# Performance work log

Hardware: AMD Instinct MI355X
Metric: run time of the kernel (lower is better)

The kernel has to match this reference:

```python
"""Two-layer hybrid decoder trunk with parallel head-group token mixing.

Each layer runs a macaron SwiGLU FFN pair around one parallel token-mixing sub-layer:
  x = x + 1/2 * SwiGLU_1(RMSNorm(x))
  h = RMSNorm(x); p = h @ W_in   (one combined projection, columns split among head groups)
    group A (8 ch-groups, 512 ch): Conformer conv module: GLU -> causal depthwise conv(31) -> LayerNorm -> swish
    group B (8 heads, 512 ch):     chunked causal spatial gating: u * (tril(W_s) v_chunk + b), chunks of 128
    group C (16 q heads / 4 kv heads, 1024 ch): sliding-window(128) GQA with per-head sinks, partial rotary
  x = x + concat(A, B, C) @ W_out
  x = x + 1/2 * SwiGLU_2(RMSNorm(x))
Final RMSNorm.

Inputs: x (BATCH, SEQ, D_MODEL) float32, positions (BATCH, SEQ) int32, per-layer weights stacked on a
leading DEPTH axis. Output: (BATCH, SEQ, D_MODEL).
"""
import jax, jax.numpy as jnp
from jax import lax

D_MODEL = 2048
BATCH = 4
SEQ = 4096
DEPTH = 2

D_MIX = D_MODEL
HEAD_DIM = 64
N_Q_HEADS = 16
N_KV_HEADS = 4
GQ = N_Q_HEADS // N_KV_HEADS
WINDOW = 128
ATTN_BLOCK = 128
ROT_DIM = HEAD_DIM // 4
ROPE_THETA = 500000.0
CONV_GROUPS = 8
CONV_CH = CONV_GROUPS * HEAD_DIM
CONV_WIDTH = 31
SGU_HEADS = 8
SGU_CH = SGU_HEADS * HEAD_DIM
SGU_CHUNK = 128
D_FF = 5632
FFN_RESIDUAL_WEIGHT = 0.5
NORM_EPS = 1e-5

Q_END = N_Q_HEADS * HEAD_DIM
K_END = Q_END + N_KV_HEADS * HEAD_DIM
V_END = K_END + N_KV_HEADS * HEAD_DIM
CONV_END = V_END + 2 * CONV_CH
IN_COLS = CONV_END + 2 * SGU_CH


def rms_norm(x, g):
    xf = x.astype(jnp.float32)
    y = xf * lax.rsqrt(jnp.mean(xf * xf, axis=-1, keepdims=True) + NORM_EPS)
    return (y * g.astype(jnp.float32)).astype(x.dtype)


def layer_norm(x, g, b):
    xf = x.astype(jnp.float32)
    mu = jnp.mean(xf, axis=-1, keepdims=True)
    xc = xf - mu
    y = xc * lax.rsqrt(jnp.mean(xc * xc, axis=-1, keepdims=True) + NORM_EPS)
    return (y * g.astype(jnp.float32) + b.astype(jnp.float32)).astype(x.dtype)


def swiglu(h, w_in, w_out):
    gu = h @ w_in
    return (jax.nn.silu(gu[..., :D_FF]) * gu[..., D_FF:]) @ w_out


def rope_tables(positions):
    inv_freq = 1.0 / (ROPE_THETA ** (jnp.arange(0, ROT_DIM, 2, dtype=jnp.float32) / ROT_DIM))
    ang = positions.astype(jnp.float32)[..., None] * inv_freq
    return jnp.cos(ang), jnp.sin(ang)


def apply_partial_rope(t, cos, sin):
    half = ROT_DIM // 2
    t1 = t[..., :half].astype(jnp.float32)
    t2 = t[..., half:ROT_DIM].astype(jnp.float32)
    c = cos[:, :, None, :]
    s = sin[:, :, None, :]
    rot = jnp.concatenate([t1 * c - t2 * s, t2 * c + t1 * s], axis=-1).astype(t.dtype)
    return jnp.concatenate([rot, t[..., ROT_DIM:]], axis=-1)


def sliding_window_attention(q, k, v, sinks):
    B, S = q.shape[0], q.shape[1]
    nb = S // ATTN_BLOCK
    qb = q.reshape(B, nb, ATTN_BLOCK, N_KV_HEADS, GQ, HEAD_DIM)

    def with_prev(t):
        tb = t.reshape(B, nb, ATTN_BLOCK, N_KV_HEADS, HEAD_DIM)
        prev = jnp.concatenate([jnp.zeros_like(tb[:, :1]), tb[:, :-1]], axis=1)
        return jnp.concatenate([prev, tb], axis=2)

    kk, vv = with_prev(k), with_prev(v)
    scores = jnp.einsum('bnqhgd,bnkhd->bnhgqk', qb, kk).astype(jnp.float32) * (HEAD_DIM ** -0.5)
    qi = jnp.arange(ATTN_BLOCK)[:, None]
    kj = jnp.arange(2 * ATTN_BLOCK)[None, :]
    dist = qi + ATTN_BLOCK - kj
    band = (dist >= 0) & (dist < WINDOW)
    kpos = jnp.arange(nb)[:, None, None] * ATTN_BLOCK + kj[None] - ATTN_BLOCK
    mask = band[None] & (kpos >= 0)
    scores = jnp.where(mask[None, :, None, None], scores, jnp.float32(-1e30))
    s = sinks.astype(jnp.float32).reshape(N_KV_HEADS, GQ)[None, None, :, :, None, None]
    m = jnp.maximum(jnp.max(scores, axis=-1, keepdims=True), s)
    p = jnp.exp(scores - m)
    p = p / (jnp.sum(p, axis=-1, keepdims=True) + jnp.exp(s - m))
    out = jnp.einsum('bnhgqk,bnkhd->bnqhgd', p.astype(v.dtype), vv)
    return out.reshape(B, S, N_Q_HEADS * HEAD_DIM)


def conv_module(a, dw_w, dw_b, ln_g, ln_b):
    h = a[..., :CONV_CH] * jax.nn.sigmoid(a[..., CONV_CH:])
    hp = jnp.pad(h, ((0, 0), (CONV_WIDTH - 1, 0), (0, 0)))
    y = lax.conv_general_dilated(hp, dw_w[:, None, :].astype(h.dtype), window_strides=(1,),
                                 padding='VALID', dimension_numbers=('NWC', 'WIO', 'NWC'),
                                 feature_group_count=CONV_CH) + dw_b
    return jax.nn.silu(layer_norm(y, ln_g, ln_b))


def spatial_gating(a, ln_g, ln_b, w_s, b_s):
    B, S = a.shape[0], a.shape[1]
    u = a[..., :SGU_CH]
    v = layer_norm(a[..., SGU_CH:], ln_g, ln_b)
    vb = v.reshape(B, S // SGU_CHUNK, SGU_CHUNK, SGU_HEADS, HEAD_DIM)
    causal = jnp.tril(jnp.ones((SGU_CHUNK, SGU_CHUNK), dtype=bool))
    ws = jnp.where(causal[None], w_s, jnp.zeros_like(w_s))
    mixed = jnp.einsum('hts,bnshd->bnthd', ws, vb) + b_s.T[None, None, :, :, None]
    return u * mixed.reshape(B, S, SGU_CH)


def setup_inputs(seed: int = 0) -> dict:
    key = jax.random.key(seed)
    ks = jax.random.split(key, 24)
    L, D, F = DEPTH, D_MODEL, D_FF
    nrm = lambda k, shape, scale: jax.random.normal(k, shape, jnp.float32) * scale
    gain = lambda k, shape: 1.0 + 0.05 * jax.random.normal(k, shape, jnp.float32)
    x = jax.random.normal(ks[0], (BATCH, SEQ, D), jnp.float32)
    offs = jax.random.randint(ks[1], (BATCH, 1), 0, 1024, dtype=jnp.int32)
    positions = (jnp.arange(SEQ, dtype=jnp.int32)[None, :] + offs).astype(jnp.int32)
    return {
        'x': x,
        'positions': positions,
        'norm_ffn1': gain(ks[2], (L, D)),
        'ffn1_w_in': nrm(ks[3], (L, D, 2 * F), D ** -0.5),
        'ffn1_w_out': nrm(ks[4], (L, F, D), F ** -0.5),
        'norm_mix': gain(ks[5], (L, D)),
        'w_in': nrm(ks[6], (L, D, IN_COLS), D ** -0.5),
        'conv_dw_w': nrm(ks[7], (L, CONV_WIDTH, CONV_CH), CONV_WIDTH ** -0.5),
        'conv_dw_b': nrm(ks[8], (L, CONV_CH), 0.02),
        'conv_ln_g': gain(ks[9], (L, CONV_CH)),
        'conv_ln_b': nrm(ks[10], (L, CONV_CH), 0.02),
        'sgu_ln_g': gain(ks[11], (L, SGU_CH)),
        'sgu_ln_b': nrm(ks[12], (L, SGU_CH), 0.02),
        'sgu_w': nrm(ks[13], (L, SGU_HEADS, SGU_CHUNK, SGU_CHUNK), SGU_CHUNK ** -0.5),
        'sgu_b': 1.0 + 0.1 * jax.random.normal(ks[14], (L, SGU_HEADS, SGU_CHUNK), jnp.float32),
        'attn_sinks': nrm(ks[15], (L, N_Q_HEADS), 0.5),
        'w_out': nrm(ks[16], (L, D_MIX, D), D_MIX ** -0.5),
        'norm_ffn2': gain(ks[17], (L, D)),
        'ffn2_w_in': nrm(ks[18], (L, D, 2 * F), D ** -0.5),
        'ffn2_w_out': nrm(ks[19], (L, F, D), F ** -0.5),
        'final_norm': gain(ks[20], (D,)),
    }


def reference(x, positions, norm_ffn1, ffn1_w_in, ffn1_w_out, norm_mix, w_in, conv_dw_w, conv_dw_b,
              conv_ln_g, conv_ln_b, sgu_ln_g, sgu_ln_b, sgu_w, sgu_b, attn_sinks, w_out,
              norm_ffn2, ffn2_w_in, ffn2_w_out, final_norm):
    B, S = x.shape[0], x.shape[1]
    cos, sin = rope_tables(positions)
    for l in range(DEPTH):
        h = rms_norm(x, norm_ffn1[l])
        x = x + FFN_RESIDUAL_WEIGHT * swiglu(h, ffn1_w_in[l], ffn1_w_out[l])
        h = rms_norm(x, norm_mix[l])
        p = h @ w_in[l]
        q = apply_partial_rope(p[..., :Q_END].reshape(B, S, N_Q_HEADS, HEAD_DIM), cos, sin)
        k = apply_partial_rope(p[..., Q_END:K_END].reshape(B, S, N_KV_HEADS, HEAD_DIM), cos, sin)
        v = p[..., K_END:V_END].reshape(B, S, N_KV_HEADS, HEAD_DIM)
        attn = sliding_window_attention(q, k, v, attn_sinks[l])
        conv = conv_module(p[..., V_END:CONV_END], conv_dw_w[l], conv_dw_b[l],
                           conv_ln_g[l], conv_ln_b[l])
        sgu = spatial_gating(p[..., CONV_END:], sgu_ln_g[l], sgu_ln_b[l],
                             sgu_w[l], sgu_b[l])
        x = x + jnp.concatenate([attn, conv, sgu], axis=-1) @ w_out[l]
        h = rms_norm(x, norm_ffn2[l])
        x = x + FFN_RESIDUAL_WEIGHT * swiglu(h, ffn2_w_in[l], ffn2_w_out[l])
    return rms_norm(x, final_norm)
```

## Files before the change

kernel.hip:

```cpp
#include <hip/hip_runtime.h>
#include <hip/hip_cooperative_groups.h>
#include <cstdio>
#include <cstdint>
namespace cg = cooperative_groups;
namespace pg8 {
#define PG8_LAS __attribute__((address_space(3)))
typedef unsigned short bf16_t;
typedef short bf16x8 __attribute__((ext_vector_type(8)));
typedef float f32x4 __attribute__((ext_vector_type(4)));
typedef unsigned u32x4 __attribute__((ext_vector_type(4)));
constexpr int BM = 256, BK = 64, HALF = 128, HTB = HALF * BK * 2  , STAGE_BYTES = 8 * HTB, NXCD = 8, WGM = 8;

__host__ __device__ __forceinline__ int lds_byte(int r, int c) { const int st = (r >> 4) * 2 + (c >> 5), rr = r & 15, cc = c & 31, ob = rr * 64 + cc * 2; return st * 1024 + (ob ^ (((ob >> 9) & 1) << 5)); }
__host__ __device__ __forceinline__ void stage_rc(int b, int& R, int& C) { const int st = b / 1024, sb = b % 1024, swz = sb ^ (((sb >> 9) & 1) << 5); R = (st >> 1) * 16 + swz / 64; C = (st & 1) * 32 + (swz % 64) / 2; }
__host__ __device__ __forceinline__ int perm32(int rho) { const int n = rho >> 4, i = rho & 15; return 8 * (i >> 2) + 4 * n + (i & 3); }

struct Unit { int pm, pn; };
struct Gemm { const bf16_t* A; const bf16_t* Bt; int M, N, K; };

struct StaticOrder {
    int nM, nN, nwg, G, c;
    __host__ __device__ void init(int M, int N, int G_, int c_) { nM = M / BM; nN = N / BM; nwg = nM * nN; G = G_; c = c_; }
    __host__ __device__ bool next(int i, Unit& u) const {
        const long L = (long)i * G + c; if (L >= nwg) return false;
// ... 105 lines not shown
#pragma unroll
            for (int b = 0; b < 2; ++b)
#pragma unroll
                for (int m = 0; m < 4; ++m)
#pragma unroll
                    for (int n = 0; n < 2; ++n) acc[a][b][m][n] = (f32x4){0.f, 0.f, 0.f, 0.f};
        cur = nxt; cA = nA; cB = nB; ++ui;
        if constexpr (ALIGN_EPI) { if (wr == 1) PG8_BAR; }
    }
    PG8_WAIT_V(0);
    if constexpr (!ALIGN_EPI) { if (wr == 0) PG8_BAR; }
    PG8_BAR;
    if constexpr (Epi::AFTER_DRAIN) { E.fused(acc, cur, wr, wc, fr, fq, lds, wid, lane); S.done(cur); }
#undef PG8_SA
#undef PG8_SB
#undef PG8_STAGE
#undef PG8_LDA
#undef PG8_LDB
#undef PG8_MMA
#undef PG8_WAIT_V
#undef PG8_WAIT_L
#undef PG8_BAR
#undef PG8_SCHED
}
}

#define LAS __attribute__((address_space(3)))
typedef unsigned short bf16;
typedef unsigned v4u __attribute__((ext_vector_type(4)));
typedef unsigned v2u __attribute__((ext_vector_type(2)));
typedef float f32x4 __attribute__((ext_vector_type(4)));
typedef short bf16x8 __attribute__((ext_vector_type(8)));
typedef LAS unsigned char* ldsp;

constexpr int M = 16384, D = 2048, FF = 5632, NFF = 2 * FF, NIN = 3584, PW = 3072, SEQ = 4096;
constexpr float EPS = 1e-5f, LOG2E = 1.4426950408889634f;
constexpr int NTHREADS = 512, NWAVES = 8;
constexpr int LDS_BYTES = 147456;

constexpr size_t MiB = 1u << 20;
constexpr size_t WS_SS = 1 * MiB;
constexpr size_t WS_CS = 2 * MiB;
constexpr size_t WS_W = 4 * MiB;
constexpr size_t WL_F1I = 0, WL_F1O = 44 * MiB, WL_IN = 66 * MiB, WL_OUT = 80 * MiB, WL_F2I = 88 * MiB, WL_F2O = 132 * MiB, WL_SIZE = 154 * MiB;
constexpr size_t WS_XB = WS_W + 2 * WL_SIZE;
constexpr size_t WS_ACT = WS_XB + 64 * MiB;
constexpr size_t WS_P = WS_ACT, WS_MX = WS_ACT + 96 * MiB;
constexpr size_t WS_END = WS_ACT + 176 * MiB;

__device__ __forceinline__ float bflo(unsigned u) { return __uint_as_float(u << 16); }
__device__ __forceinline__ float bfhi(unsigned u) { return __uint_as_float(u & 0xffff0000u); }
__device__ __forceinline__ unsigned pk(float lo, float hi) { return pg8::cvt_pk_bf16(lo, hi); }
__device__ __forceinline__ float wave_sum(float v) {
#pragma unroll
    for (int o = 1; o < 64; o <<= 1) v += __shfl_xor(v, o);
    return v;
}
__device__ __forceinline__ float fast_sigmoid(float x) { return __builtin_amdgcn_rcpf(1.0f + __builtin_amdgcn_exp2f(-x * LOG2E)); }

struct EpiSwiGLU {
    static constexpr bool PERM = true, AFTER_DRAIN = false;
    bf16* O; const float* ss;
    __device__ __forceinline__ void operator()(const f32x4 (&acc)[2][2][4][2], const pg8::Unit& u, int wr, int wc, int fr, int fq) const {
        const int row0 = u.pm * 256 + wr * 64 + fr, col0 = u.pn * 128 + wc * 32 + 8 * fq;
#pragma unroll
        for (int ai = 0; ai < 2; ++ai)
#pragma unroll
            for (int m = 0; m < 4; ++m) {
                const int row = row0 + ai * 128 + m * 16;
                const float r = rsqrtf(ss[row] * (1.0f / D) + EPS);
                float o[8];
#pragma unroll
                for (int n = 0; n < 2; ++n)
#pragma unroll
                    for (int i = 0; i < 4; ++i) { const float g = acc[ai][0][m][n][i] * r, uu = acc[ai][1][m][n][i] * r; o[4 * n + i] = g * fast_sigmoid(g) * uu; }
                v4u w; w.x = pk(o[0], o[1]); w.y = pk(o[2], o[3]); w.z = pk(o[4], o[5]); w.w = pk(o[6], o[7]);
                *(v4u*)(O + (size_t)row * FF + col0) = w;
                if (m & 1) asm volatile("" ::: "memory");
            }
    }
};
struct EpiResid {
    static constexpr bool PERM = true, AFTER_DRAIN = false;
    const float* base; float* out; bf16* xb; float* ss_out; float scale;
    __device__ __forceinline__ void operator()(const f32x4 (&acc)[2][2][4][2], const pg8::Unit& u, int wr, int wc, int fr, int fq) const {
        const int row0 = u.pm * 256 + wr * 64 + fr, col0 = u.pn * 256 + wc * 32 + 8 * fq;
#pragma unroll
        for (int ai = 0; ai < 2; ++ai)
#pragma unroll
            for (int m = 0; m < 4; ++m) {
                const int row = row0 + ai * 128 + m * 16; float sq = 0.f;
#pragma unroll
                for (int bj = 0; bj < 2; ++bj) {
                    const size_t off = (size_t)row * D + col0 + bj * 128;
                    const f32x4 b0 = *(const f32x4*)(base + off), b1 = *(const f32x4*)(base + off + 4);
                    const f32x4 x0 = b0 + acc[ai][bj][m][0] * scale, x1 = b1 + acc[ai][bj][m][1] * scale;
                    *(f32x4*)(out + off) = x0; *(f32x4*)(out + off + 4) = x1;
                    v4u w; w.x = pk(x0[0], x0[1]); w.y = pk(x0[2], x0[3]); w.z = pk(x1[0], x1[1]); w.w = pk(x1[2], x1[3]);
                    *(v4u*)(xb + off) = w;
                    sq += (x0[0] * x0[0] + x0[1] * x0[1]) + (x0[2] * x0[2] + x0[3] * x0[3]) + (x1[0] * x1[0] + x1[1] * x1[1]) + (x1[2] * x1[2] + x1[3] * x1[3]);
                }
                sq += __shfl_xor(sq, 16); sq += __shfl_xor(sq, 32);
                if (fq == 0) unsafeAtomicAdd(ss_out + row, sq);
                asm volatile("" ::: "memory");
            }
    }
};
struct EpiMixIn {
    static constexpr bool PERM = true, AFTER_DRAIN = false;
// ... 64 lines not shown
struct Args {
    const float* x; const int* pos;
    const float *norm_ffn1, *ffn1_w_in, *ffn1_w_out, *norm_mix, *w_in, *conv_dw_w, *conv_dw_b, *conv_ln_g, *conv_ln_b, *sgu_ln_g, *sgu_ln_b, *sgu_w, *sgu_b, *attn_sinks, *w_out,
        *norm_ffn2, *ffn2_w_in, *ffn2_w_out, *final_norm;
    float* out; unsigned char* ws;
};

__device__ __forceinline__ void prologue(const Args& a, ldsp lds, int gw, int NGW, int lane, int wave) {
    LAS float* scr = (LAS float*)(lds + wave * 16384);
    constexpr int I_FI = (D / 64) * (NFF / 32), I_FO = (FF / 64) * (D / 32), I_IN = (D / 64) * (NIN / 32), I_OUT = (D / 64) * (D / 32);
    constexpr int I_LAYER = 2 * I_FI + 2 * I_FO + I_IN + I_OUT;
    for (int it = gw; it < 2 * I_LAYER; it += NGW) {
        const int l = it / I_LAYER; int r = it % I_LAYER;
        unsigned char* wl = a.ws + WS_W + (size_t)l * WL_SIZE;
        if (r < I_FI) { convert_matrix(a.ffn1_w_in + (size_t)l * D * NFF, D, NFF, a.norm_ffn1 + l * D, (bf16*)(wl + WL_F1I), 1, r, scr, lane); continue; } r -= I_FI;
        if (r < I_FI) { convert_matrix(a.ffn2_w_in + (size_t)l * D * NFF, D, NFF, a.norm_ffn2 + l * D, (bf16*)(wl + WL_F2I), 1, r, scr, lane); continue; } r -= I_FI;
        if (r < I_IN) { convert_matrix(a.w_in + (size_t)l * D * NIN, D, NIN, a.norm_mix + l * D, (bf16*)(wl + WL_IN), 2, r, scr, lane); continue; } r -= I_IN;
        if (r < I_FO) { convert_matrix(a.ffn1_w_out + (size_t)l * FF * D, FF, D, nullptr, (bf16*)(wl + WL_F1O), 0, r, scr, lane); continue; } r -= I_FO;
        if (r < I_FO) { convert_matrix(a.ffn2_w_out + (size_t)l * FF * D, FF, D, nullptr, (bf16*)(wl + WL_F2O), 0, r, scr, lane); continue; } r -= I_FO;
        convert_matrix(a.w_out + (size_t)l * D * D, D, D, nullptr, (bf16*)(wl + WL_OUT), 0, r, scr, lane);
    }
}

__device__ __forceinline__ void prologue_rows(const Args& a, int gw, int NGW, int lane, int gtid, int NGT) {
    bf16* XB = (bf16*)(a.ws + WS_XB); float* ss0 = (float*)(a.ws + WS_SS);
    for (int m = gw; m < M; m += NGW) {
        const f32x4* xr = (const f32x4*)(a.x + (size_t)m * D) + lane; v2u* o8 = (v2u*)(XB + (size_t)m * D) + lane; float s = 0.f;
#pragma unroll
        for (int j = 0; j < 8; ++j) { const f32x4 v = xr[64 * j]; s += (v[0] * v[0] + v[1] * v[1]) + (v[2] * v[2] + v[3] * v[3]); v2u w; w.x = pk(v[0], v[1]); w.y = pk(v[2], v[3]); o8[64 * j] = w; }
        s = wave_sum(s);
        if (lane == 0) ss0[m] = s;
    }
    for (int i = gtid; i < 6 * M; i += NGT) ss0[M + i] = 0.f;
    float* cs = (float*)(a.ws + WS_CS);
    for (int i = gtid; i < M * 8; i += NGT) {
        const int m = i >> 3, f = i & 7;
        const float invf[8] = {1.0f, 0.193922758102417f, 0.03760603070259094f, 0.00729266507551074f, 0.001414213445968926f, 0.00027424818836152554f, 5.318296462064609e-05f, 1.0313385246263351e-05f};
        float fr_ = invf[0];
#pragma unroll
        for (int k = 1; k < 8; ++k) fr_ = (f == k) ? invf[k] : fr_;
        const float ang = (float)a.pos[m] * fr_;
        double t = (double)ang * 0.15915494309189533577; t -= __builtin_rint(t);
        const float tf = (float)t;
        cs[(size_t)m * 16 + f] = __builtin_amdgcn_cosf(tf); cs[(size_t)m * 16 + 8 + f] = __builtin_amdgcn_sinf(tf);
    }
}

#define MFMA16(a, b, c) __builtin_amdgcn_mfma_f32_16x16x32_bf16(a, b, c, 0, 0, 0)

__device__ __forceinline__ void attn_unit(ldsp lds, const bf16* P, bf16* MX, const float* sinks, int b, int n, int g, int tid) {
    const int lane = tid & 63, wid = tid >> 6, fr = lane & 15, fq = lane >> 4;
    ldsp Kl = lds; ldsp Vl = lds + 36864;
    const int tok0 = b * SEQ + n * 128;
#pragma unroll
    for (int i = 0; i < 4; ++i) {
        const int p = tid + 512 * i, key = p >> 3, ch = p & 7;
        v4u kv = {0u, 0u, 0u, 0u}, vv = {0u, 0u, 0u, 0u};
        if (n > 0 || key >= 128) { const bf16* src = P + (size_t)(tok0 - 128 + key) * PW + 64 * g + 8 * ch; kv = *(const v4u*)(src + 1024); vv = *(const v4u*)(src + 1280); }
        *(LAS v4u*)(Kl + key * 144 + ch * 16) = kv;
#pragma unroll
        for (int j = 0; j < 8; ++j) { const unsigned e = (vv[j >> 1] >> (16 * (j & 1))) & 0xffffu; *(LAS unsigned short*)(Vl + (8 * ch + j) * 528 + key * 2) = (unsigned short)e; }
    }
    __syncthreads();
    const int hq = 4 * g + (wid >> 1), half = wid & 1;
    const float sink = sinks[hq];
    for (int mt = 0; mt < 4; ++mt) {
        const int mp = 4 * half + mt;
        const bf16* qrow = P + (size_t)(tok0 + 16 * mp + fr) * PW + 64 * hq + 8 * fq;
        const bf16x8 q0 = *(const bf16x8*)qrow, q1 = *(const bf16x8*)(qrow + 32);
        f32x4 s[9];
#pragma unroll
        for (int kt = 0; kt < 9; ++kt) {
            ldsp kp = Kl + (16 * (mp + kt) + fr) * 144 + fq * 16;
            const bf16x8 k0 = *(const LAS bf16x8*)kp, k1 = *(const LAS bf16x8*)(kp + 64);
            f32x4 z = {0.f, 0.f, 0.f, 0.f};
            z = MFMA16(k0, q0, z); z = MFMA16(k1, q1, z); s[kt] = z;
        }
#pragma unroll
        for (int i = 0; i < 4; ++i) { if (!(4 * fq + i > fr)) s[0][i] = -1e30f; if (!(4 * fq + i <= fr)) s[8][i] = -1e30f; }
        if (n == 0) {
#pragma unroll
            for (int kt = 0; kt < 8; ++kt) if (mp + kt < 8) s[kt] = (f32x4){-1e30f, -1e30f, -1e30f, -1e30f};
        }
        float mx = sink;
#pragma unroll
        for (int kt = 0; kt < 9; ++kt) mx = fmaxf(mx, fmaxf(fmaxf(s[kt][0], s[kt][1]), fmaxf(s[kt][2], s[kt][3])));
        mx = fmaxf(mx, __shfl_xor(mx, 16)); mx = fmaxf(mx, __shfl_xor(mx, 32));
        float sum = 0.f;
#pragma unroll
        for (int kt = 0; kt < 9; ++kt)
#pragma unroll
            for (int i = 0; i < 4; ++i) { const float p = __builtin_amdgcn_exp2f((s[kt][i] - mx) * LOG2E); s[kt][i] = p; sum += p; }
        sum += __shfl_xor(sum, 16); sum += __shfl_xor(sum, 32);
        sum += __builtin_amdgcn_exp2f((sink - mx) * LOG2E);
        const float inv = 1.0f / sum;
        f32x4 o[4];
#pragma unroll
        for (int nd = 0; nd < 4; ++nd) o[nd] = (f32x4){0.f, 0.f, 0.f, 0.f};
#pragma unroll
        for (int sp = 0; sp < 5; ++sp) {
            const int tA = mp + 2 * sp, tB = (sp < 4) ? tA + 1 : tA;
            v4u pw; pw.x = pk(s[2 * sp][0], s[2 * sp][1]); pw.y = pk(s[2 * sp][2], s[2 * sp][3]);
            const int iB = (sp < 4) ? 2 * sp + 1 : 8;
            if (sp < 4) { pw.z = pk(s[iB][0], s[iB][1]); pw.w = pk(s[iB][2], s[iB][3]); } else { pw.z = 0u; pw.w = 0u; }
            const bf16x8 pf = __builtin_bit_cast(bf16x8, pw);
#pragma unroll
            for (int nd = 0; nd < 4; ++nd) {
                ldsp vr = Vl + (16 * nd + fr) * 528 + 8 * fq;
                v4u vw; const v2u va = *(const LAS v2u*)(vr + 32 * tA), vb = *(const LAS v2u*)(vr + 32 * tB);
                vw.x = va.x; vw.y = va.y; vw.z = vb.x; vw.w = vb.y;
                o[nd] = MFMA16(__builtin_bit_cast(bf16x8, vw), pf, o[nd]);
            }
        }
        bf16* orow = MX + (size_t)(tok0 + 16 * mp + fr) * D + 64 * hq + 4 * fq;
#pragma unroll
        for (int nd = 0; nd < 4; ++nd) { v2u w; w.x = pk(o[nd][0] * inv, o[nd][1] * inv); w.y = pk(o[nd][2] * inv, o[nd][3] * inv); *(v2u*)(orow + 16 * nd) = w; }
    }
    __syncthreads();
}

__device__ __forceinline__ void conv_unit(ldsp lds, const bf16* P, bf16* MX, const float* dw_w, const float* dw_b, const float* ln_g, const float* ln_b, int cu, int tid) {
    const int lane = tid & 63, wid = tid >> 6;
    const int tok0 = 64 * cu, s0 = tok0 & (SEQ - 1);
    for (int p = tid; p < 94 * 64; p += NTHREADS) {
        const int r = p >> 6, c = p & 63; v4u v = {0u, 0u, 0u, 0u};
        if (s0 - 30 + r >= 0) v = *(const v4u*)(P + (size_t)(tok0 - 30 + r) * PW + 1536 + 8 * c);
        *(LAS v4u*)(lds + r * 1040 + c * 16) = v;
    }
    __syncthreads();
    const int c0 = 8 * lane;
    float acc[8][8];
#pragma unroll
    for (int t = 0; t < 8; ++t)
#pragma unroll
        for (int c = 0; c < 8; ++c) acc[t][c] = 0.f;
#pragma unroll 1
    for (int j = 0; j < 31; ++j) {
        const f32x4 w0 = *(const f32x4*)(dw_w + j * 512 + c0), w1 = *(const f32x4*)(dw_w + j * 512 + c0 + 4);
#pragma unroll
        for (int t = 0; t < 8; ++t) {
            const v4u hv = *(const LAS v4u*)(lds + (8 * wid + t + j) * 1040 + lane * 16);
            acc[t][0] += bflo(hv.x) * w0[0]; acc[t][1] += bfhi(hv.x) * w0[1]; acc[t][2] += bflo(hv.y) * w0[2]; acc[t][3] += bfhi(hv.y) * w0[3];
            acc[t][4] += bflo(hv.z) * w1[0]; acc[t][5] += bfhi(hv.z) * w1[1]; acc[t][6] += bflo(hv.w) * w1[2]; acc[t][7] += bfhi(hv.w) * w1[3];
        }
    }
    const f32x4 bb0 = *(const f32x4*)(dw_b + c0), bb1 = *(const f32x4*)(dw_b + c0 + 4), g0 = *(const f32x4*)(ln_g + c0), g1 = *(const f32x4*)(ln_g + c0 + 4), e0 = *(const f32x4*)(ln_b + c0), e1 = *(const f32x4*)(ln_b + c0 + 4);
#pragma unroll
    for (int t = 0; t < 8; ++t) {
        float y[8]; float s = 0.f;
#pragma unroll
        for (int c = 0; c < 8; ++c) { y[c] = acc[t][c] + (c < 4 ? bb0[c & 3] : bb1[c & 3]); s += y[c]; }
        const float mean = wave_sum(s) * (1.0f / 512.0f); float q = 0.f;
#pragma unroll
        for (int c = 0; c < 8; ++c) { y[c] -= mean; q += y[c] * y[c]; }
        const float rstd = rsqrtf(wave_sum(q) * (1.0f / 512.0f) + EPS);
#pragma unroll
        for (int c = 0; c < 8; ++c) { const float yn = y[c] * rstd * (c < 4 ? g0[c & 3] : g1[c & 3]) + (c < 4 ? e0[c & 3] : e1[c & 3]); y[c] = yn * fast_sigmoid(yn); }
        v4u w; w.x = pk(y[0], y[1]); w.y = pk(y[2], y[3]); w.z = pk(y[4], y[5]); w.w = pk(y[6], y[7]);
        *(v4u*)(MX + (size_t)(tok0 + 8 * wid + t) * D + 1024 + c0) = w;
    }
    __syncthreads();
}

__device__ __forceinline__ void sgu_unit(ldsp lds, const bf16* P, bf16* MX, const float* ln_g, const float* ln_b, const float* w_s, const float* b_s, int ck, int hf, int tid) {
    const int lane = tid & 63, wid = tid >> 6, fr = lane & 15, fq = lane >> 4;
    const int tok0 = 128 * ck, c0 = 8 * lane;
    {
        const f32x4 g0 = *(const f32x4*)(ln_g + c0), g1 = *(const f32x4*)(ln_g + c0 + 4), e0 = *(const f32x4*)(ln_b + c0), e1 = *(const f32x4*)(ln_b + c0 + 4);
#pragma unroll 2
        for (int i = 0; i < 16; ++i) {
            const int sidx = 16 * wid + i;
            const v4u raw = *(const v4u*)(P + (size_t)(tok0 + sidx) * PW + 2560 + c0);
            float v[8] = {bflo(raw.x), bfhi(raw.x), bflo(raw.y), bfhi(raw.y), bflo(raw.z), bfhi(raw.z), bflo(raw.w), bfhi(raw.w)};
            float s = 0.f;
#pragma unroll
            for (int c = 0; c < 8; ++c) s += v[c];
            const float mean = wave_sum(s) * (1.0f / 512.0f); float q = 0.f;
#pragma unroll
            for (int c = 0; c < 8; ++c) { v[c] -= mean; q += v[c] * v[c]; }
            const float rstd = rsqrtf(wave_sum(q) * (1.0f / 512.0f) + EPS);
            if ((lane >> 5) == hf) {
#pragma unroll
                for (int c = 0; c < 8; ++c) { const float vn = v[c] * rstd * (c < 4 ? g0[c & 3] : g1[c & 3]) + (c < 4 ? e0[c & 3] : e1[c & 3]);
                    *(LAS unsigned short*)(lds + ((c0 & 255) + c) * 272 + 2 * sidx) = (unsigned short)(pk(vn, 0.f) & 0xffffu); }
            }
        }
    }
    __syncthreads();
    const int hl = wid >> 1, hh = 4 * hf + hl, th = wid & 1;
    for (int m = 0; m < 4; ++m) {
        const int t0 = 64 * th + 16 * m, t = t0 + fr;
        f32x4 acc[4];
#pragma unroll
        for (int nd = 0; nd < 4; ++nd) acc[nd] = (f32x4){0.f, 0.f, 0.f, 0.f};
        const float* wrow = w_s + ((size_t)hh * 128 + t) * 128;
        const int nks = (t0 + 15) / 32 + 1;
        for (int ks = 0; ks < nks; ++ks) {
            const int sb = 32 * ks + 8 * fq;
            f32x4 wa = *(const f32x4*)(wrow + sb), wb = *(const f32x4*)(wrow + sb + 4);
#pragma unroll
            for (int i = 0; i < 4; ++i) { wa[i] = (sb + i <= t) ? wa[i] : 0.f; wb[i] = (sb + 4 + i <= t) ? wb[i] : 0.f; }
            v4u ww; ww.x = pk(wa[0], wa[1]); ww.y = pk(wa[2], wa[3]); ww.z = pk(wb[0], wb[1]); ww.w = pk(wb[2], wb[3]);
            const bf16x8 wf = __builtin_bit_cast(bf16x8, ww);
#pragma unroll
            for (int nd = 0; nd < 4; ++nd) {
                const bf16x8 vf = *(const LAS bf16x8*)(lds + (64 * hl + 16 * nd + fr) * 272 + 64 * ks + 16 * fq);
                acc[nd] = MFMA16(vf, wf, acc[nd]);
            }
        }
        const float bias = b_s[hh * 128 + t];
#pragma unroll
        for (int nd = 0; nd < 4; ++nd) {
            const int ch = 64 * hh + 16 * nd + 4 * fq;
            const v2u uu = *(const v2u*)(P + (size_t)(tok0 + t) * PW + 2048 + ch);
            v2u w; w.x = pk((acc[nd][0] + bias) * bflo(uu.x), (acc[nd][1] + bias) * bfhi(uu.x)); w.y = pk((acc[nd][2] + bias) * bflo(uu.y), (acc[nd][3] + bias) * bfhi(uu.y));
            *(v2u*)(MX + (size_t)(tok0 + t) * D + 1536 + ch) = w;
        }
    }
    __syncthreads();
}

#define XB_TMO      128
#define XB_XCNT(j)  (256  + 64 * (j))
#define XB_XSUB(j)  (1280 + 64 * (j))
#define XB_XGEN(j)  (2304 + 64 * (j))
#define XB_TOP      3328
#define XB_TOPGEN   3392
#define XCD_BAR_WORDS 3456
#define XB_SPIN_CAP (1u << 23)

__device__ __forceinline__ unsigned xb_ld(unsigned* p)              { return __hip_atomic_load(p, __ATOMIC_RELAXED, __HIP_MEMORY_SCOPE_AGENT); }
__device__ __forceinline__ unsigned xb_add(unsigned* p, unsigned v) { return __hip_atomic_fetch_add(p, v, __ATOMIC_RELAXED, __HIP_MEMORY_SCOPE_AGENT); }
__device__ __forceinline__ unsigned xb_xcc_id() { return (unsigned)__builtin_amdgcn_s_getreg((3 << 11) | 20) & 0xFu; }
#define XB_SPIN(cond, bar) do { unsigned _sp = 0; while (cond) { __builtin_amdgcn_s_sleep(1); \
    if ((++_sp & 255u) == 0u) { if (xb_ld(&(bar)[XB_TMO])) break; if (_sp > XB_SPIN_CAP) { atomicAdd(&(bar)[XB_TMO], 1u); break; } } } } while (0)

struct XcdBarrier {
    unsigned* bar; unsigned x;
    volatile LAS unsigned* st;
};

__device__ __forceinline__ XcdBarrier xcd_barrier_post(unsigned* bar, volatile LAS unsigned* st) {
    XcdBarrier b; b.bar = bar; b.x = xb_xcc_id(); b.st = st;
    if (threadIdx.x == 0) (void)xb_add(&bar[XB_XCNT(b.x)], 1u);
    return b;
}
__device__ __forceinline__ void xcd_barrier_complete(unsigned* bar, unsigned x, unsigned& nloc, unsigned& nx) {
    const unsigned G = gridDim.x * gridDim.y * gridDim.z;
    unsigned sum, cnt, mine, sp = 0u;
    for (;;) {
        sum = 0u; cnt = 0u; mine = 0u;
#pragma unroll
        for (unsigned j = 0; j < 16; ++j) { const unsigned c = xb_ld(&bar[XB_XCNT(j)]); sum += c; cnt += (c > 0u) ? 1u : 0u; mine = (j == x) ? c : mine; }
        if (sum == G) break;
        __builtin_amdgcn_s_sleep(1);
        if ((++sp & 255u) == 0u) { if (xb_ld(&bar[XB_TMO])) break; if (sp > XB_SPIN_CAP) { atomicAdd(&bar[XB_TMO], 1u); break; } }
    }
    nloc = mine > 0u ? mine : 1u; nx = cnt > 0u ? cnt : 1u;
}

__device__ __forceinline__ void xcd_barrier(const XcdBarrier& b) {
    asm volatile("s_waitcnt vmcnt(0)" ::: "memory");
    __syncthreads();
    if (threadIdx.x == 0) {
        unsigned* bar = b.bar;
        __builtin_amdgcn_s_waitcnt(0);
        unsigned nloc = b.st[0], nx = b.st[1];
        if (nloc == 0u) { xcd_barrier_complete(bar, b.x, nloc, nx); b.st[0] = nloc; b.st[1] = nx; }
// ... 17 lines not shown
    }
    __syncthreads();
}

typedef const __attribute__((address_space(4))) Args* kargp;
__device__ __forceinline__ kargp kargs() { kargp p = (kargp)__builtin_amdgcn_kernarg_segment_ptr(); asm volatile("" : "+s"(p)); return p; }
__global__ void __launch_bounds__(NTHREADS, 2) fwd_megakernel(Args a_unused) {
    extern __shared__ __attribute__((aligned(16))) unsigned char lds_raw[];
    cg::grid_group grid = cg::this_grid();
    ldsp lds = (ldsp)lds_raw;
    const int tid = threadIdx.x, lane = tid & 63, wave = __builtin_amdgcn_readfirstlane(tid >> 6);
    const int G = gridDim.x, bid = blockIdx.x;
    const int gw = bid * NWAVES + wave, NGW = G * NWAVES, gtid = bid * NTHREADS + tid, NGT = G * NTHREADS;
    unsigned char* ws = kargs()->ws;

#ifndef PROBE_PRO
#define PROBE_PRO 1
#endif
#ifndef PROBE_MIX
#define PROBE_MIX 1
#endif
#ifndef PROBE_FFI
#define PROBE_FFI 1
#endif
    volatile LAS unsigned* bar_st = (volatile LAS unsigned*)(lds + LDS_BYTES - 64);
    if (tid < 2) bar_st[tid] = 0u;
    if (bid == 0) { unsigned* bw = (unsigned*)a_unused.ws; for (int i = tid; i < XCD_BAR_WORDS; i += NTHREADS) bw[i] = 0u; }
    for (int rep = 0; rep < PROBE_PRO; ++rep) prologue(a_unused, lds, gw, NGW, lane, wave);
    prologue_rows(a_unused, gw, NGW, lane, gtid, NGT);
    grid.sync();
    const XcdBarrier xbar = xcd_barrier_post((unsigned*)ws, bar_st);

    for (int step = 0; step < 6; ++step) {
        const int l = step / 3, sub = step % 3;
        ws = kargs()->ws; const unsigned char* wl = ws + WS_W + (size_t)l * WL_SIZE;
        float* ssb = (float*)(ws + WS_SS); const float* cs = (const float*)(ws + WS_CS);
        bf16* XB = (bf16*)(ws + WS_XB); bf16* ACT = (bf16*)(ws + WS_ACT); bf16* PB = (bf16*)(ws + WS_P); bf16* MX = (bf16*)(ws + WS_MX);
        const float* ss_in = ssb + (size_t)step * M; float* ss_out = ssb + (size_t)(step + 1) * M;
        const bf16* A2; const bf16* B2; int K2; float scale;
        if (sub != 1) {
            pg8::Gemm g{XB, (const bf16*)(wl + (sub == 0 ? WL_F1I : WL_F2I)), M, NFF, D}; pg8::StaticOrder S; S.init(M, NFF, G, bid);
            EpiSwiGLU E{ACT, ss_in};
            for (int rep = 0; rep < PROBE_FFI; ++rep) pg8::gemm_phase<EpiSwiGLU, pg8::StaticOrder, true, true>(lds, g, S, E);
            xcd_barrier(xbar);
            A2 = ACT; B2 = (const bf16*)(wl + (sub == 0 ? WL_F1O : WL_F2O)); K2 = FF; scale = 0.5f;
        } else {
            {
                pg8::Gemm g{XB, (const bf16*)(wl + WL_IN), M, NIN, D}; pg8::StaticOrder S; S.init(M, NIN, G, bid);
                EpiMixIn E{PB, ss_in, cs};
                pg8::gemm_phase<EpiMixIn, pg8::StaticOrder, true, true>(lds, g, S, E);
            }
            xcd_barrier(xbar);
            for (int rep = 0; rep < PROBE_MIX; ++rep)
            for (int u = bid; u < 1024; u += G) {
                kargp a = kargs(); int tl = threadIdx.x; asm volatile("" : "+v"(tl));
                if (u < 512) attn_unit(lds, PB, MX, a->attn_sinks + l * 16, u >> 7, (u & 127) >> 2, u & 3, tl);
                else if (u < 768) conv_unit(lds, PB, MX, a->conv_dw_w + (size_t)l * 31 * 512, a->conv_dw_b + l * 512, a->conv_ln_g + l * 512, a->conv_ln_b + l * 512, u - 512, tl);
                else sgu_unit(lds, PB, MX, a->sgu_ln_g + l * 512, a->sgu_ln_b + l * 512, a->sgu_w + (size_t)l * 8 * 128 * 128, a->sgu_b + l * 8 * 128, (u - 768) >> 1, (u - 768) & 1, tl);
            }
            xcd_barrier(xbar);
            A2 = MX; B2 = (const bf16*)(wl + WL_OUT); K2 = D; scale = 1.0f;
        }
        {
            pg8::Gemm g{A2, B2, M, D, K2}; pg8::StaticOrder S; S.init(M, D, G, bid);
            kargp a = kargs(); float* outp = a->out;
            EpiResid E{step == 0 ? a->x : (const float*)outp, outp, XB, ss_out, scale};
            pg8::gemm_phase<EpiResid, pg8::StaticOrder, true, true>(lds, g, S, E);
        }
        xcd_barrier(xbar);
    }
    {
        kargp a = kargs(); const float* ss = (const float*)(a->ws + WS_SS) + (size_t)6 * M; float* outp = a->out; const float* fng = a->final_norm;
        for (int m = gw; m < M; m += NGW) {
            const float r = rsqrtf(ss[m] * (1.0f / D) + EPS);
            f32x4* xr = (f32x4*)(outp + (size_t)m * D) + lane; const f32x4* gr = (const f32x4*)fng + lane;
#pragma unroll
            for (int j = 0; j < 8; ++j) { const f32x4 v = xr[64 * j], gg = gr[64 * j]; xr[64 * j] = v * r * gg; }
        }
    }
}

extern "C" void kernel_launch(void* const* d_in, const int* in_sizes, int n_in, void* d_out, int out_size, void* d_ws, size_t ws_size, hipStream_t stream) {
    static int grid_blocks = 0;
    if (grid_blocks == 0) {
        if (n_in != 21 || out_size != M * D || ws_size < WS_END) { fprintf(stderr, "kernel_launch: unexpected shapes (n_in %d out %d ws %zu need %zu)\n", n_in, out_size, ws_size, (size_t)WS_END); grid_blocks = -1; return; }
        int dev = 0, cus = 0, per_cu = 0;
        (void)hipGetDevice(&dev);
        (void)hipDeviceGetAttribute(&cus, hipDeviceAttributeMultiprocessorCount, dev);
        if (hipFuncSetAttribute((const void*)fwd_megakernel, hipFuncAttributeMaxDynamicSharedMemorySize, LDS_BYTES) != hipSuccess) { fprintf(stderr, "kernel_launch: hipFuncSetAttribute failed\n"); grid_blocks = -1; return; }
        if (hipOccupancyMaxActiveBlocksPerMultiprocessor(&per_cu, (const void*)fwd_megakernel, NTHREADS, LDS_BYTES) != hipSuccess || per_cu < 1) { fprintf(stderr, "kernel_launch: occupancy query says %d\n", per_cu); per_cu = 1; (void)hipGetLastError(); }
        grid_blocks = cus * per_cu;
    }
    if (grid_blocks < 0) return;
    Args a{};
    a.x = (const float*)d_in[0]; a.pos = (const int*)d_in[1];
    a.norm_ffn1 = (const float*)d_in[2]; a.ffn1_w_in = (const float*)d_in[3]; a.ffn1_w_out = (const float*)d_in[4]; a.norm_mix = (const float*)d_in[5]; a.w_in = (const float*)d_in[6];
    a.conv_dw_w = (const float*)d_in[7]; a.conv_dw_b = (const float*)d_in[8]; a.conv_ln_g = (const float*)d_in[9]; a.conv_ln_b = (const float*)d_in[10];
    a.sgu_ln_g = (const float*)d_in[11]; a.sgu_ln_b = (const float*)d_in[12]; a.sgu_w = (const float*)d_in[13]; a.sgu_b = (const float*)d_in[14]; a.attn_sinks = (const float*)d_in[15];
    a.w_out = (const float*)d_in[16]; a.norm_ffn2 = (const float*)d_in[17]; a.ffn2_w_in = (const float*)d_in[18]; a.ffn2_w_out = (const float*)d_in[19]; a.final_norm = (const float*)d_in[20];
    a.out = (float*)d_out; a.ws = (unsigned char*)d_ws;
    void* args[] = {&a};
    hipError_t e = hipLaunchCooperativeKernel((const void*)fwd_megakernel, dim3(grid_blocks), dim3(NTHREADS), args, LDS_BYTES, stream);
    if (e != hipSuccess) fprintf(stderr, "kernel_launch: cooperative launch failed: %s (grid %d)\n", hipGetErrorString(e), grid_blocks);
}
```

Baseline: 5.573 ms.

## Retune token-mixing units: DPP reductions, load prefetch, smaller conv tiles with LDS weights

Replaces the shuffle-based wave reduction with DPP row operations plus a readlane broadcast. The attention unit now issues K/V and first Q loads before the LDS writes and prefetches the next Q tile, and its softmax exponent is folded into a single FMA. The conv unit halves its tokens per unit, which doubles the unit count to 512. It stages the depthwise weights in LDS and uses packed two-wide fp32 math. The SGU unit batches its LN input loads and preloads the weight rows and the gate operand before the MFMAs. The aim is to hide global-load latency and shorten reductions in the mixing phase, at the cost of more registers and extra LDS staging of the conv halo.

```diff
diff --git a/kernel.hip b/kernel.hip
--- a/kernel.hip
+++ b/kernel.hip
@@ -181,9 +181,13 @@
 __device__ __forceinline__ float bfhi(unsigned u) { return __uint_as_float(u & 0xffff0000u); }
 __device__ __forceinline__ unsigned pk(float lo, float hi) { return pg8::cvt_pk_bf16(lo, hi); }
 __device__ __forceinline__ float wave_sum(float v) {
-#pragma unroll
-    for (int o = 1; o < 64; o <<= 1) v += __shfl_xor(v, o);
-    return v;
+    v += __builtin_bit_cast(float, __builtin_amdgcn_update_dpp(0, __builtin_bit_cast(int, v), 0x111, 0xf, 0xf, true));
+    v += __builtin_bit_cast(float, __builtin_amdgcn_update_dpp(0, __builtin_bit_cast(int, v), 0x112, 0xf, 0xf, true));
+    v += __builtin_bit_cast(float, __builtin_amdgcn_update_dpp(0, __builtin_bit_cast(int, v), 0x114, 0xf, 0xf, true));
+    v += __builtin_bit_cast(float, __builtin_amdgcn_update_dpp(0, __builtin_bit_cast(int, v), 0x118, 0xf, 0xf, true));
+    v += __builtin_bit_cast(float, __builtin_amdgcn_update_dpp(0, __builtin_bit_cast(int, v), 0x142, 0xa, 0xf, false));
+    v += __builtin_bit_cast(float, __builtin_amdgcn_update_dpp(0, __builtin_bit_cast(int, v), 0x143, 0xc, 0xf, false));
+    return __builtin_bit_cast(float, __builtin_amdgcn_readlane(__builtin_bit_cast(int, v), 63));
 }
 __device__ __forceinline__ float fast_sigmoid(float x) { return __builtin_amdgcn_rcpf(1.0f + __builtin_amdgcn_exp2f(-x * LOG2E)); }
 
@@ -354,22 +358,30 @@
     const int lane = tid & 63, wid = tid >> 6, fr = lane & 15, fq = lane >> 4;
     ldsp Kl = lds; ldsp Vl = lds + 36864;
     const int tok0 = b * SEQ + n * 128;
+    const int hq = 4 * g + (wid >> 1), half = wid & 1;
+    v4u kvr[4], vvr[4];
 #pragma unroll
     for (int i = 0; i < 4; ++i) {
         const int p = tid + 512 * i, key = p >> 3, ch = p & 7;
-        v4u kv = {0u, 0u, 0u, 0u}, vv = {0u, 0u, 0u, 0u};
-        if (n > 0 || key >= 128) { const bf16* src = P + (size_t)(tok0 - 128 + key) * PW + 64 * g + 8 * ch; kv = *(const v4u*)(src + 1024); vv = *(const v4u*)(src + 1280); }
-        *(LAS v4u*)(Kl + key * 144 + ch * 16) = kv;
-#pragma unroll
-        for (int j = 0; j < 8; ++j) { const unsigned e = (vv[j >> 1] >> (16 * (j & 1))) & 0xffffu; *(LAS unsigned short*)(Vl + (8 * ch + j) * 528 + key * 2) = (unsigned short)e; }
+        kvr[i] = (v4u){0u, 0u, 0u, 0u}; vvr[i] = (v4u){0u, 0u, 0u, 0u};
+        if (n > 0 || key >= 128) { const bf16* src = P + (size_t)(tok0 - 128 + key) * PW + 64 * g + 8 * ch; kvr[i] = *(const v4u*)(src + 1024); vvr[i] = *(const v4u*)(src + 1280); }
+    }
+    const bf16* qbase = P + (size_t)(tok0 + 64 * half + fr) * PW + 64 * hq + 8 * fq;
+    bf16x8 qn0 = *(const bf16x8*)qbase, qn1 = *(const bf16x8*)(qbase + 32);
+    const float sink = sinks[hq];
+#pragma unroll
+    for (int i = 0; i < 4; ++i) {
+        const int p = tid + 512 * i, key = p >> 3, ch = p & 7;
+        *(LAS v4u*)(Kl + key * 144 + ch * 16) = kvr[i];
+#pragma unroll
+        for (int j = 0; j < 8; ++j) { const unsigned e = (vvr[i][j >> 1] >> (16 * (j & 1))) & 0xffffu; *(LAS unsigned short*)(Vl + (8 * ch + j) * 528 + key * 2) = (unsigned short)e; }
     }
     __syncthreads();
-    const int hq = 4 * g + (wid >> 1), half = wid & 1;
-    const float sink = sinks[hq];
+#pragma unroll 1
     for (int mt = 0; mt < 4; ++mt) {
         const int mp = 4 * half + mt;
-        const bf16* qrow = P + (size_t)(tok0 + 16 * mp + fr) * PW + 64 * hq + 8 * fq;
-        const bf16x8 q0 = *(const bf16x8*)qrow, q1 = *(const bf16x8*)(qrow + 32);
+        const bf16x8 q0 = qn0, q1 = qn1;
+        { const bf16* qnx = qbase + (size_t)(16 * (mt < 3 ? mt + 1 : 3)) * PW; qn0 = *(const bf16x8*)qnx; qn1 = *(const bf16x8*)(qnx + 32); }
         f32x4 s[9];
 #pragma unroll
         for (int kt = 0; kt < 9; ++kt) {
@@ -388,13 +400,13 @@
 #pragma unroll
         for (int kt = 0; kt < 9; ++kt) mx = fmaxf(mx, fmaxf(fmaxf(s[kt][0], s[kt][1]), fmaxf(s[kt][2], s[kt][3])));
         mx = fmaxf(mx, __shfl_xor(mx, 16)); mx = fmaxf(mx, __shfl_xor(mx, 32));
-        float sum = 0.f;
+        float sum = 0.f; const float mxl = mx * LOG2E;
 #pragma unroll
         for (int kt = 0; kt < 9; ++kt)
 #pragma unroll
-            for (int i = 0; i < 4; ++i) { const float p = __builtin_amdgcn_exp2f((s[kt][i] - mx) * LOG2E); s[kt][i] = p; sum += p; }
+            for (int i = 0; i < 4; ++i) { const float p = __builtin_amdgcn_exp2f(s[kt][i] * LOG2E - mxl); s[kt][i] = p; sum += p; }
         sum += __shfl_xor(sum, 16); sum += __shfl_xor(sum, 32);
-        sum += __builtin_amdgcn_exp2f((sink - mx) * LOG2E);
+        sum += __builtin_amdgcn_exp2f(sink * LOG2E - mxl);
         const float inv = 1.0f / sum;
         f32x4 o[4];
 #pragma unroll
@@ -421,45 +433,57 @@
     __syncthreads();
 }
 
+typedef float f32x2 __attribute__((ext_vector_type(2)));
 __device__ __forceinline__ void conv_unit(ldsp lds, const bf16* P, bf16* MX, const float* dw_w, const float* dw_b, const float* ln_g, const float* ln_b, int cu, int tid) {
     const int lane = tid & 63, wid = tid >> 6;
-    const int tok0 = 64 * cu, s0 = tok0 & (SEQ - 1);
-    for (int p = tid; p < 94 * 64; p += NTHREADS) {
-        const int r = p >> 6, c = p & 63; v4u v = {0u, 0u, 0u, 0u};
-        if (s0 - 30 + r >= 0) v = *(const v4u*)(P + (size_t)(tok0 - 30 + r) * PW + 1536 + 8 * c);
-        *(LAS v4u*)(lds + r * 1040 + c * 16) = v;
+    const int tok0 = 32 * cu, s0 = tok0 & (SEQ - 1);
+    ldsp Wl = lds + 65536;
+    v4u st[8]; f32x4 sw[8];
+#pragma unroll
+    for (int i = 0; i < 8; ++i) {
+        const int p = tid + NTHREADS * i, r = p >> 6, c = p & 63; st[i] = (v4u){0u, 0u, 0u, 0u};
+        if (p < 3968 && s0 - 30 + r >= 0) st[i] = *(const v4u*)(P + (size_t)(tok0 - 30 + r) * PW + 1536 + 8 * c);
+        sw[i] = (f32x4){0.f, 0.f, 0.f, 0.f};
+        if (p < 3968) sw[i] = *(const f32x4*)(dw_w + 4 * p);
+    }
+#pragma unroll
+    for (int i = 0; i < 8; ++i) {
+        const int p = tid + NTHREADS * i, r = p >> 6, c = p & 63;
+        if (p < 3968) { *(LAS v4u*)(lds + r * 1040 + c * 16) = st[i]; *(LAS f32x4*)(Wl + p * 16) = sw[i]; }
     }
     __syncthreads();
     const int c0 = 8 * lane;
-    float acc[8][8];
-#pragma unroll
-    for (int t = 0; t < 8; ++t)
-#pragma unroll
-        for (int c = 0; c < 8; ++c) acc[t][c] = 0.f;
+    f32x2 acc[4][4];
+#pragma unroll
+    for (int t = 0; t < 4; ++t)
+#pragma unroll
+        for (int k = 0; k < 4; ++k) acc[t][k] = (f32x2){0.f, 0.f};
+    ldsp rb = lds + (4 * wid) * 1040 + lane * 16; ldsp wb = Wl + lane * 32;
 #pragma unroll 1
     for (int j = 0; j < 31; ++j) {
-        const f32x4 w0 = *(const f32x4*)(dw_w + j * 512 + c0), w1 = *(const f32x4*)(dw_w + j * 512 + c0 + 4);
-#pragma unroll
-        for (int t = 0; t < 8; ++t) {
-            const v4u hv = *(const LAS v4u*)(lds + (8 * wid + t + j) * 1040 + lane * 16);
-            acc[t][0] += bflo(hv.x) * w0[0]; acc[t][1] += bfhi(hv.x) * w0[1]; acc[t][2] += bflo(hv.y) * w0[2]; acc[t][3] += bfhi(hv.y) * w0[3];
-            acc[t][4] += bflo(hv.z) * w1[0]; acc[t][5] += bfhi(hv.z) * w1[1]; acc[t][6] += bflo(hv.w) * w1[2]; acc[t][7] += bfhi(hv.w) * w1[3];
+        const f32x4 w0 = *(const LAS f32x4*)(wb + j * 2048), w1 = *(const LAS f32x4*)(wb + j * 2048 + 16);
+        const f32x2 wv[4] = {{w0[0], w0[1]}, {w0[2], w0[3]}, {w1[0], w1[1]}, {w1[2], w1[3]}};
+#pragma unroll
+        for (int t = 0; t < 4; ++t) {
+            const v4u hv = *(const LAS v4u*)(rb + (t + j) * 1040);
+#pragma unroll
+            for (int k = 0; k < 4; ++k) { const f32x2 h2 = {bflo(hv[k]), bfhi(hv[k])}; acc[t][k] += h2 * wv[k]; }
         }
     }
     const f32x4 bb0 = *(const f32x4*)(dw_b + c0), bb1 = *(const f32x4*)(dw_b + c0 + 4), g0 = *(const f32x4*)(ln_g + c0), g1 = *(const f32x4*)(ln_g + c0 + 4), e0 = *(const f32x4*)(ln_b + c0), e1 = *(const f32x4*)(ln_b + c0 + 4);
 #pragma unroll
-    for (int t = 0; t < 8; ++t) {
-        float y[8]; float s = 0.f;
-#pragma unroll
-        for (int c = 0; c < 8; ++c) { y[c] = acc[t][c] + (c < 4 ? bb0[c & 3] : bb1[c & 3]); s += y[c]; }
-        const float mean = wave_sum(s) * (1.0f / 512.0f); float q = 0.f;
-#pragma unroll
-        for (int c = 0; c < 8; ++c) { y[c] -= mean; q += y[c] * y[c]; }
-        const float rstd = rsqrtf(wave_sum(q) * (1.0f / 512.0f) + EPS);
-#pragma unroll
-        for (int c = 0; c < 8; ++c) { const float yn = y[c] * rstd * (c < 4 ? g0[c & 3] : g1[c & 3]) + (c < 4 ? e0[c & 3] : e1[c & 3]); y[c] = yn * fast_sigmoid(yn); }
-        v4u w; w.x = pk(y[0], y[1]); w.y = pk(y[2], y[3]); w.z = pk(y[4], y[5]); w.w = pk(y[6], y[7]);
-        *(v4u*)(MX + (size_t)(tok0 + 8 * wid + t) * D + 1024 + c0) = w;
+    for (int t = 0; t < 4; ++t) {
+        f32x4 y0 = (f32x4){acc[t][0][0], acc[t][0][1], acc[t][1][0], acc[t][1][1]} + bb0, y1 = (f32x4){acc[t][2][0], acc[t][2][1], acc[t][3][0], acc[t][3][1]} + bb1;
+        const float s = (y0[0] + y0[1]) + (y0[2] + y0[3]) + (y1[0] + y1[1]) + (y1[2] + y1[3]);
+        const float mean = wave_sum(s) * (1.0f / 512.0f);
+        y0 = y0 - mean; y1 = y1 - mean;
+        const float q = (y0[0] * y0[0] + y0[1] * y0[1]) + (y0[2] * y0[2] + y0[3] * y0[3]) + (y1[0] * y1[0] + y1[1] * y1[1]) + (y1[2] * y1[2] + y1[3] * y1[3]);
+        const float rstd = __builtin_amdgcn_rsqf(wave_sum(q) * (1.0f / 512.0f) + EPS);
+        y0 = y0 * rstd * g0 + e0; y1 = y1 * rstd * g1 + e1;
+#pragma unroll
+        for (int c = 0; c < 4; ++c) { y0[c] = y0[c] * fast_sigmoid(y0[c]); y1[c] = y1[c] * fast_sigmoid(y1[c]); }
+        v4u w; w.x = pk(y0[0], y0[1]); w.y = pk(y0[2], y0[3]); w.z = pk(y1[0], y1[1]); w.w = pk(y1[2], y1[3]);
+        *(v4u*)(MX + (size_t)(tok0 + 4 * wid + t) * D + 1024 + c0) = w;
     }
     __syncthreads();
 }
@@ -467,29 +491,35 @@
 __device__ __forceinline__ void sgu_unit(ldsp lds, const bf16* P, bf16* MX, const float* ln_g, const float* ln_b, const float* w_s, const float* b_s, int ck, int hf, int tid) {
     const int lane = tid & 63, wid = tid >> 6, fr = lane & 15, fq = lane >> 4;
     const int tok0 = 128 * ck, c0 = 8 * lane;
+    const int hl = wid >> 1, hh = 4 * hf + hl, th = wid & 1;
     {
         const f32x4 g0 = *(const f32x4*)(ln_g + c0), g1 = *(const f32x4*)(ln_g + c0 + 4), e0 = *(const f32x4*)(ln_b + c0), e1 = *(const f32x4*)(ln_b + c0 + 4);
-#pragma unroll 2
-        for (int i = 0; i < 16; ++i) {
-            const int sidx = 16 * wid + i;
-            const v4u raw = *(const v4u*)(P + (size_t)(tok0 + sidx) * PW + 2560 + c0);
-            float v[8] = {bflo(raw.x), bfhi(raw.x), bflo(raw.y), bfhi(raw.y), bflo(raw.z), bfhi(raw.z), bflo(raw.w), bfhi(raw.w)};
+#pragma unroll 1
+        for (int i4 = 0; i4 < 16; i4 += 4) {
+        v4u raw4[4];
+#pragma unroll
+        for (int i = 0; i < 4; ++i) raw4[i] = *(const v4u*)(P + (size_t)(tok0 + 16 * wid + i4 + i) * PW + 2560 + c0);
+#pragma unroll
+        for (int i = 0; i < 4; ++i) {
+            const int sidx = 16 * wid + i4 + i; const v4u rw = raw4[i];
+            float v[8] = {bflo(rw.x), bfhi(rw.x), bflo(rw.y), bfhi(rw.y), bflo(rw.z), bfhi(rw.z), bflo(rw.w), bfhi(rw.w)};
             float s = 0.f;
 #pragma unroll
             for (int c = 0; c < 8; ++c) s += v[c];
             const float mean = wave_sum(s) * (1.0f / 512.0f); float q = 0.f;
 #pragma unroll
             for (int c = 0; c < 8; ++c) { v[c] -= mean; q += v[c] * v[c]; }
-            const float rstd = rsqrtf(wave_sum(q) * (1.0f / 512.0f) + EPS);
+            const float rstd = __builtin_amdgcn_rsqf(wave_sum(q) * (1.0f / 512.0f) + EPS);
             if ((lane >> 5) == hf) {
 #pragma unroll
                 for (int c = 0; c < 8; ++c) { const float vn = v[c] * rstd * (c < 4 ? g0[c & 3] : g1[c & 3]) + (c < 4 ? e0[c & 3] : e1[c & 3]);
                     *(LAS unsigned short*)(lds + ((c0 & 255) + c) * 272 + 2 * sidx) = (unsigned short)(pk(vn, 0.f) & 0xffffu); }
             }
         }
+        }
     }
     __syncthreads();
-    const int hl = wid >> 1, hh = 4 * hf + hl, th = wid & 1;
+#pragma unroll 1
     for (int m = 0; m < 4; ++m) {
         const int t0 = 64 * th + 16 * m, t = t0 + fr;
         f32x4 acc[4];
@@ -497,25 +527,33 @@
         for (int nd = 0; nd < 4; ++nd) acc[nd] = (f32x4){0.f, 0.f, 0.f, 0.f};
         const float* wrow = w_s + ((size_t)hh * 128 + t) * 128;
         const int nks = (t0 + 15) / 32 + 1;
-        for (int ks = 0; ks < nks; ++ks) {
-            const int sb = 32 * ks + 8 * fq;
-            f32x4 wa = *(const f32x4*)(wrow + sb), wb = *(const f32x4*)(wrow + sb + 4);
-#pragma unroll
-            for (int i = 0; i < 4; ++i) { wa[i] = (sb + i <= t) ? wa[i] : 0.f; wb[i] = (sb + 4 + i <= t) ? wb[i] : 0.f; }
-            v4u ww; ww.x = pk(wa[0], wa[1]); ww.y = pk(wa[2], wa[3]); ww.z = pk(wb[0], wb[1]); ww.w = pk(wb[2], wb[3]);
-            const bf16x8 wf = __builtin_bit_cast(bf16x8, ww);
-#pragma unroll
-            for (int nd = 0; nd < 4; ++nd) {
-                const bf16x8 vf = *(const LAS bf16x8*)(lds + (64 * hl + 16 * nd + fr) * 272 + 64 * ks + 16 * fq);
-                acc[nd] = MFMA16(vf, wf, acc[nd]);
-            }
-        }
+        f32x4 wa[4], wb[4];
+#pragma unroll
+        for (int ks = 0; ks < 4; ++ks) { const int kk = ks < nks ? ks : 0; wa[ks] = *(const f32x4*)(wrow + 32 * kk + 8 * fq); wb[ks] = *(const f32x4*)(wrow + 32 * kk + 8 * fq + 4); }
         const float bias = b_s[hh * 128 + t];
+        v2u uu[4];
+#pragma unroll
+        for (int nd = 0; nd < 4; ++nd) uu[nd] = *(const v2u*)(P + (size_t)(tok0 + t) * PW + 2048 + 64 * hh + 16 * nd + 4 * fq);
+#pragma unroll
+        for (int ks = 0; ks < 4; ++ks) {
+            if (ks < nks) {
+                const int sb = 32 * ks + 8 * fq;
+                f32x4 xa = wa[ks], xb = wb[ks];
+#pragma unroll
+                for (int i = 0; i < 4; ++i) { xa[i] = (sb + i <= t) ? xa[i] : 0.f; xb[i] = (sb + 4 + i <= t) ? xb[i] : 0.f; }
+                v4u ww; ww.x = pk(xa[0], xa[1]); ww.y = pk(xa[2], xa[3]); ww.z = pk(xb[0], xb[1]); ww.w = pk(xb[2], xb[3]);
+                const bf16x8 wf = __builtin_bit_cast(bf16x8, ww);
+#pragma unroll
+                for (int nd = 0; nd < 4; ++nd) {
+                    const bf16x8 vf = *(const LAS bf16x8*)(lds + (64 * hl + 16 * nd + fr) * 272 + 64 * ks + 16 * fq);
+                    acc[nd] = MFMA16(vf, wf, acc[nd]);
+                }
+            }
+        }
 #pragma unroll
         for (int nd = 0; nd < 4; ++nd) {
             const int ch = 64 * hh + 16 * nd + 4 * fq;
-            const v2u uu = *(const v2u*)(P + (size_t)(tok0 + t) * PW + 2048 + ch);
-            v2u w; w.x = pk((acc[nd][0] + bias) * bflo(uu.x), (acc[nd][1] + bias) * bfhi(uu.x)); w.y = pk((acc[nd][2] + bias) * bflo(uu.y), (acc[nd][3] + bias) * bfhi(uu.y));
+            v2u w; w.x = pk((acc[nd][0] + bias) * bflo(uu[nd].x), (acc[nd][1] + bias) * bfhi(uu[nd].x)); w.y = pk((acc[nd][2] + bias) * bflo(uu[nd].y), (acc[nd][3] + bias) * bfhi(uu[nd].y));
             *(v2u*)(MX + (size_t)(tok0 + t) * D + 1536 + ch) = w;
         }
     }
@@ -639,11 +677,11 @@
             }
             xcd_barrier(xbar);
             for (int rep = 0; rep < PROBE_MIX; ++rep)
-            for (int u = bid; u < 1024; u += G) {
+            for (int u = bid; u < 1280; u += G) {
                 kargp a = kargs(); int tl = threadIdx.x; asm volatile("" : "+v"(tl));
                 if (u < 512) attn_unit(lds, PB, MX, a->attn_sinks + l * 16, u >> 7, (u & 127) >> 2, u & 3, tl);
-                else if (u < 768) conv_unit(lds, PB, MX, a->conv_dw_w + (size_t)l * 31 * 512, a->conv_dw_b + l * 512, a->conv_ln_g + l * 512, a->conv_ln_b + l * 512, u - 512, tl);
-                else sgu_unit(lds, PB, MX, a->sgu_ln_g + l * 512, a->sgu_ln_b + l * 512, a->sgu_w + (size_t)l * 8 * 128 * 128, a->sgu_b + l * 8 * 128, (u - 768) >> 1, (u - 768) & 1, tl);
+                else if (u < 1024) conv_unit(lds, PB, MX, a->conv_dw_w + (size_t)l * 31 * 512, a->conv_dw_b + l * 512, a->conv_ln_g + l * 512, a->conv_ln_b + l * 512, u - 512, tl);
+                else sgu_unit(lds, PB, MX, a->sgu_ln_g + l * 512, a->sgu_ln_b + l * 512, a->sgu_w + (size_t)l * 8 * 128 * 128, a->sgu_b + l * 8 * 128, (u - 1024) >> 1, (u - 1024) & 1, tl);
             }
             xcd_barrier(xbar);
             A2 = MX; B2 = (const bf16*)(wl + WL_OUT); K2 = D; scale = 1.0f;
```

Result: no change. 5.504 ms (-1.2%).
